# Optimization experiments

Measured on AMD Instinct MI355X. Metric: run time of the kernel, lower is better.

The kernel has to match this reference:

```python
import math
import jax, jax.numpy as jnp
from jax import lax
import numpy as np

D_MODEL = 2048
BATCH = 4
SEQ = 4096
DEPTH = 2

CTX_LEN = 256
GRID_W = 64
NORM_EPS = 1e-6

HY_WIDTH = D_MODEL
HY_EMB = 33
HY_BANDS = (HY_EMB - 1) // 2
HY_FILTER_HIDDEN = 64
HY_FAST_DECAY_PCT = 0.3
HY_SLOW_DECAY_PCT = 1.5
HY_DECAY_TARGET = 1e-2

RET_HEADS = 8
RET_QK_DIM = D_MODEL // RET_HEADS
RET_V_DIM = 2 * D_MODEL // RET_HEADS
RET_QK_WIDTH = RET_HEADS * RET_QK_DIM
RET_V_WIDTH = RET_HEADS * RET_V_DIM
RET_CHUNK = 128
ROPE_BASE = 10000.0

SPLIT_SIZES = (RET_QK_WIDTH, RET_QK_WIDTH, RET_V_WIDTH, RET_V_WIDTH, 3 * HY_WIDTH, HY_WIDTH, 2 * D_MODEL)
IN_WIDTH = sum(SPLIT_SIZES)
ADA_WIDTH = 3 * D_MODEL


def rmsnorm(x, g):
    xf = x.astype(jnp.float32)
    y = xf * lax.rsqrt(jnp.mean(xf * xf, axis=-1, keepdims=True) + NORM_EPS)
    return (y * g.astype(jnp.float32)).astype(x.dtype)


def ada_modulation(cond, ada_w, ada_b):
    mod = jax.nn.silu(cond) @ ada_w + ada_b
    return jnp.split(mod, 3, axis=-1)


def short_conv(u, w, b):
    L = u.shape[1]
    up = jnp.pad(u, ((0, 0), (1, 1), (0, 0)))
    return up[:, 0:L] * w[0] + up[:, 1:L + 1] * w[1] + up[:, 2:L + 2] * w[2] + b


def hyena_filters(L, w1, b1, w2, b2, w3, b3, freq, w_out):
    t = jnp.linspace(0.0, 1.0, L, dtype=jnp.float32)[:, None]
    ang = 2.0 * math.pi * jnp.arange(L, dtype=jnp.float32)[:, None] / L
    f = jnp.linspace(1e-4, HY_BANDS - 1, HY_BANDS, dtype=jnp.float32)[None, :]
    z = jnp.concatenate([t, jnp.cos(f * ang), -jnp.sin(f * ang)], axis=-1).astype(w1.dtype)
    h = jnp.sin(freq * (z @ w1 + b1))
    h = jnp.sin(freq * (h @ w2 + b2))
    h = jnp.sin(freq * (h @ w3 + b3))
    h = (h @ w_out).astype(jnp.float32)
    max_decay = math.log(HY_DECAY_TARGET) / HY_FAST_DECAY_PCT
    min_decay = math.log(HY_DECAY_TARGET) / HY_SLOW_DECAY_PCT
    deltas = jnp.abs(jnp.linspace(min_decay, max_decay, HY_WIDTH, dtype=jnp.float32))
    window = jnp.exp(-t * deltas[None, :])
    return h[:, :HY_WIDTH] * window, h[:, HY_WIDTH:] * window


def fft_long_conv(u, hf, hb):
    L, C = hf.shape
    k = jnp.concatenate([hf, jnp.zeros((1, C), jnp.float32), hb[1:][::-1]], axis=0)
    kf = jnp.fft.rfft(k, n=2 * L, axis=0)
    uf = jnp.fft.rfft(u.astype(jnp.float32), n=2 * L, axis=1)
    y = jnp.fft.irfft(uf * kf[None], n=2 * L, axis=1)[:, :L]
    return y.astype(u.dtype)


def to_heads(u, d):
    B, L, _ = u.shape
    return u.reshape(B, L, RET_HEADS, d).transpose(0, 2, 1, 3).astype(jnp.float32)


def rotary_2d(u, row, col):
    dh = u.shape[-1]
    half, quarter = dh // 2, dh // 4
    inv = 1.0 / (ROPE_BASE ** (jnp.arange(quarter, dtype=jnp.float32) / quarter))

    def rot(part, pos):
        a = pos[:, None] * inv[None, :]
        cos, sin = jnp.cos(a), jnp.sin(a)
        p1, p2 = part[..., :quarter], part[..., quarter:]
        return jnp.concatenate([p1 * cos - p2 * sin, p1 * sin + p2 * cos], axis=-1)

    return jnp.concatenate([rot(u[..., :half], row), rot(u[..., half:], col)], axis=-1)


def retention_scan(q, k, v, log_gamma, s0):
    B, H, L, _ = q.shape
    dv = v.shape[-1]
    n = L // RET_CHUNK

    def chunks(u):
        return u.reshape(B, H, n, RET_CHUNK, u.shape[-1]).transpose(2, 0, 1, 3, 4)

    idx = jnp.arange(RET_CHUNK, dtype=jnp.float32)
    lg = log_gamma.astype(jnp.float32)[:, None]
    diff = idx[:, None] - idx[None, :]
    inner_decay = jnp.where(diff >= 0, jnp.exp(lg[:, :, None] * jnp.maximum(diff, 0.0)), 0.0)
    q_decay = jnp.exp(lg * (idx + 1.0))[:, :, None]
    k_decay = jnp.exp(lg * (RET_CHUNK - 1.0 - idx))[:, :, None]
    chunk_decay = jnp.exp(lg * RET_CHUNK)[:, :, None]

    def step(s, blk):
        qi, ki, vi = blk
        scores = jnp.einsum('bhqd,bhkd->bhqk', qi, ki) * inner_decay
        o = jnp.einsum('bhqk,bhkv->bhqv', scores, vi) + jnp.einsum('bhqd,bhdv->bhqv', qi * q_decay, s)
        s = s * chunk_decay + jnp.einsum('bhkd,bhkv->bhdv', ki * k_decay, vi)
        return s, o

    s, o = lax.scan(step, s0, (chunks(q), chunks(k), chunks(v)))
    return o.transpose(1, 2, 0, 3, 4).reshape(B, H, L, dv), s


def head_rmsnorm(o):
    return o * lax.rsqrt(jnp.mean(o * o, axis=-1, keepdims=True) + NORM_EPS)


def mixer(h, rope_pos, s0_f, s0_b, w_in, conv_w, conv_b, f_w1, f_b1, f_w2, f_b2, f_w3, f_b3,
          f_freq, f_wout, hy_bias, log_decay, w_hy_out, w_ret_out, w_o):
    B, L, _ = h.shape
    points = np.cumsum(SPLIT_SIZES)[:-1].tolist()
    q, k, v, ret_gate, hy_in, hy_gate, merge_gate = jnp.split(h @ w_in, points, axis=-1)

    hf, hb = hyena_filters(L, f_w1, f_b1, f_w2, f_b2, f_w3, f_b3, f_freq, f_wout)
    hv, hx0, hx1 = jnp.split(short_conv(hy_in, conv_w, conv_b), 3, axis=-1)
    hv = hv * hx1
    hv = fft_long_conv(hv, hf, hb) + hy_bias * hv
    hy_y = hv * hx0

    q = to_heads(q, RET_QK_DIM)
    k = to_heads(k, RET_QK_DIM) * (RET_QK_DIM ** -0.5)
    v = to_heads(v, RET_V_DIM)
    if rope_pos is not None:
        q = rotary_2d(q, rope_pos[0], rope_pos[1])
        k = rotary_2d(k, rope_pos[0], rope_pos[1])
    o_f, s_f = retention_scan(q, k, v, log_decay[0], s0_f)
    o_b, s_b = retention_scan(jnp.flip(q, 2), jnp.flip(k, 2), jnp.flip(v, 2), log_decay[1], s0_b)
    o = head_rmsnorm(o_f + jnp.flip(o_b, 2))
    ret_y = o.transpose(0, 2, 1, 3).reshape(B, L, RET_V_WIDTH).astype(h.dtype)

    g_hy, g_ret = jnp.split(merge_gate, 2, axis=-1)
    hy_out = (hy_y * jax.nn.silu(hy_gate)) @ w_hy_out
    ret_out = (ret_y * jax.nn.silu(ret_gate)) @ w_ret_out
    out = (jax.nn.sigmoid(g_hy) * hy_out + jax.nn.sigmoid(g_ret) * ret_out) @ w_o
    return out, s_f, s_b


def context_states(h_ctx, w_in, log_decay):
    kv = h_ctx @ w_in[:, RET_QK_WIDTH:2 * RET_QK_WIDTH + RET_V_WIDTH]
    k, v = jnp.split(kv, [RET_QK_WIDTH], axis=-1)
    k = to_heads(k, RET_QK_DIM) * (RET_QK_DIM ** -0.5)
    v = to_heads(v, RET_V_DIM)
    L = k.shape[2]
    pos = jnp.arange(L, dtype=jnp.float32)
    w_f = jnp.exp(log_decay[0][:, None] * (L - 1.0 - pos))
    w_b = jnp.exp(log_decay[1][:, None] * pos)
    s_f = jnp.einsum('bhld,hl,bhlv->bhdv', k, w_f, v)
    s_b = jnp.einsum('bhld,hl,bhlv->bhdv', k, w_b, v)
    return s_f, s_b


def setup_inputs(seed: int = 0) -> dict:
    key = jax.random.key(seed)
    ks = jax.random.split(key, 24)
    f32 = jnp.float32

    def nrm(k, shape, s):
        return jax.random.normal(k, shape, f32) * s

    base_decay = np.log(-np.log(1.0 - 2.0 ** (-5.0 - np.arange(RET_HEADS)))).astype(np.float32)
    return {
        "x": nrm(ks[0], (BATCH, SEQ, D_MODEL), 1.0),
        "c": nrm(ks[1], (BATCH, D_MODEL), 1.0),
        "ctx": nrm(ks[2], (BATCH, CTX_LEN, D_MODEL), 1.0),
        "c_ctx": nrm(ks[3], (D_MODEL,), 1.0),
        "ln_g": 1.0 + nrm(ks[4], (DEPTH, D_MODEL), 0.02),
        "ada_w": nrm(ks[5], (DEPTH, D_MODEL, ADA_WIDTH), 0.5 * D_MODEL ** -0.5),
        "ada_b": nrm(ks[6], (DEPTH, ADA_WIDTH), 0.02),
        "w_in": nrm(ks[7], (DEPTH, D_MODEL, IN_WIDTH), D_MODEL ** -0.5),
        "hy_conv_w": nrm(ks[8], (DEPTH, 3, 3 * HY_WIDTH), 3.0 ** -0.5),
        "hy_conv_b": nrm(ks[9], (DEPTH, 3 * HY_WIDTH), 0.02),
        "hy_filt_w1": nrm(ks[10], (DEPTH, HY_EMB, HY_FILTER_HIDDEN), HY_EMB ** -0.5),
        "hy_filt_b1": nrm(ks[11], (DEPTH, HY_FILTER_HIDDEN), 0.02),
        "hy_filt_w2": nrm(ks[12], (DEPTH, HY_FILTER_HIDDEN, HY_FILTER_HIDDEN), HY_FILTER_HIDDEN ** -0.5),
        "hy_filt_b2": nrm(ks[13], (DEPTH, HY_FILTER_HIDDEN), 0.02),
        "hy_filt_w3": nrm(ks[14], (DEPTH, HY_FILTER_HIDDEN, HY_FILTER_HIDDEN), HY_FILTER_HIDDEN ** -0.5),
        "hy_filt_b3": nrm(ks[15], (DEPTH, HY_FILTER_HIDDEN), 0.02),
        "hy_filt_freq": 1.0 + nrm(ks[16], (DEPTH, HY_FILTER_HIDDEN), 0.02),
        "hy_filt_wout": nrm(ks[17], (DEPTH, HY_FILTER_HIDDEN, 2 * HY_WIDTH), 0.2 * HY_FILTER_HIDDEN ** -0.5),
        "hy_bias": nrm(ks[18], (DEPTH, HY_WIDTH), 0.1),
        "ret_decay": jnp.asarray(base_decay)[None, None, :] + nrm(ks[19], (DEPTH, 2, RET_HEADS), 0.01),
        "w_hy_out": nrm(ks[20], (DEPTH, HY_WIDTH, D_MODEL), HY_WIDTH ** -0.5),
        "w_ret_out": nrm(ks[21], (DEPTH, RET_V_WIDTH, D_MODEL), RET_V_WIDTH ** -0.5),
        "w_o": nrm(ks[22], (DEPTH, D_MODEL, D_MODEL), D_MODEL ** -0.5),
        "final_g": 1.0 + nrm(ks[23], (D_MODEL,), 0.02),
    }


def reference(x, c, ctx, c_ctx, ln_g, ada_w, ada_b, w_in, hy_conv_w, hy_conv_b, hy_filt_w1,
              hy_filt_b1, hy_filt_w2, hy_filt_b2, hy_filt_w3, hy_filt_b3, hy_filt_freq,
              hy_filt_wout, hy_bias, ret_decay, w_hy_out, w_ret_out, w_o, final_g):
    B, L, _ = x.shape
    rows = L // GRID_W
    row = jnp.repeat(jnp.arange(rows, dtype=jnp.float32), GRID_W)
    col = jnp.tile(jnp.arange(GRID_W, dtype=jnp.float32), rows)
    zero_state = jnp.zeros((B, RET_HEADS, RET_QK_DIM, RET_V_DIM), jnp.float32)

    for i in range(DEPTH):
        log_decay = -jnp.exp(ret_decay[i].astype(jnp.float32))
        mixer_params = (w_in[i], hy_conv_w[i], hy_conv_b[i], hy_filt_w1[i], hy_filt_b1[i],
                        hy_filt_w2[i], hy_filt_b2[i], hy_filt_w3[i], hy_filt_b3[i],
                        hy_filt_freq[i], hy_filt_wout[i], hy_bias[i], log_decay,
                        w_hy_out[i], w_ret_out[i], w_o[i])

        sh_c, sc_c, g_c = ada_modulation(c_ctx[None, None, :], ada_w[i], ada_b[i])
        h_ctx = rmsnorm(ctx, ln_g[i]) * (1.0 + sc_c) + sh_c
        if i < DEPTH - 1:
            out_c, s_ctx_f, s_ctx_b = mixer(h_ctx, None, zero_state, zero_state, *mixer_params)
            ctx_next = ctx + g_c * out_c
        else:
            s_ctx_f, s_ctx_b = context_states(h_ctx, w_in[i], log_decay)
            ctx_next = ctx

        sh, sc, g = ada_modulation(c[:, None, :], ada_w[i], ada_b[i])
        h = rmsnorm(x, ln_g[i]) * (1.0 + sc) + sh
        out, _, _ = mixer(h, (row, col), s_ctx_f, s_ctx_b, *mixer_params)
        x = x + g * out
        ctx = ctx_next

    return rmsnorm(x, final_g)
```

## Files before the change

kernel.hip:

```cpp
#include <hip/hip_runtime.h>
#include <hip/hip_cooperative_groups.h>
#include <cstdio>
namespace cg = cooperative_groups;
#ifndef PROBE
#define PROBE 0
#endif

typedef unsigned short bf16_t;
typedef short bf16x8 __attribute__((ext_vector_type(8)));
typedef float f32x4 __attribute__((ext_vector_type(4)));
typedef float f32x16 __attribute__((ext_vector_type(16)));
typedef unsigned u32x4 __attribute__((ext_vector_type(4)));
typedef unsigned u32x2 __attribute__((ext_vector_type(2)));
typedef short s16x4 __attribute__((ext_vector_type(4)));
#define DI __device__ __forceinline__

DI int otid(int wid) { int t; asm volatile("v_mbcnt_lo_u32_b32 %0, -1, 0\n\tv_mbcnt_hi_u32_b32 %0, -1, %0" : "=v"(t)); return wid * 64 + t; }
DI float wsum(float v, int lane) {
#pragma unroll
  for (int o = 32; o > 0; o >>= 1) v += __int_as_float(__builtin_amdgcn_ds_bpermute((lane ^ o) << 2, __float_as_int(v)));
  return v; }
DI float bf2f(bf16_t u) { return __uint_as_float(((unsigned)u) << 16); }
typedef __bf16 bf16v2 __attribute__((ext_vector_type(2)));
typedef float f32v2 __attribute__((ext_vector_type(2)));
DI unsigned pk2(float lo, float hi) { f32v2 v = {lo, hi}; bf16v2 b = __builtin_convertvector(v, bf16v2); return __builtin_bit_cast(unsigned, b); }
DI bf16_t f2bf(float f) { return (bf16_t)(pk2(f, 0.f) & 0xffffu); }
DI float lo2f(unsigned u) { return __uint_as_float(u << 16); }
DI float hi2f(unsigned u) { return __uint_as_float(u & 0xffff0000u); }
DI float sigmoidf_(float v) { return 1.f / (1.f + __expf(-v)); }
DI float siluf_(float v) { return v / (1.f + __expf(-v)); }

constexpr int DM = 2048, NB = 4, SEQ = 4096, CTXL = 256, NLAT = NB * SEQ, NCTX = NB * CTXL, MT = NLAT + NCTX;
constexpr int INW = 24576, NH = 8, DK = 256, DV = 512, TT = SEQ + CTXL;
constexpr int LOFF = 4128, GLEN = 8320;      constexpr size_t G_LAYER = ((size_t)2048 * 8320 * 2 + 255) & ~(size_t)255;
constexpr int USTR = 6560;

constexpr size_t AL(size_t x) { return (x + 255) & ~(size_t)255; }
constexpr size_t OFF_WTIN = 0;
constexpr size_t OFF_WTHY = OFF_WTIN + AL((size_t)INW * DM * 2);
constexpr size_t OFF_WTRET = OFF_WTHY + AL((size_t)DM * DM * 2);
constexpr size_t OFF_WTO = OFF_WTRET + AL((size_t)DM * 4096 * 2);
constexpr size_t OFF_G = OFF_WTO + AL((size_t)DM * DM * 2);
constexpr size_t OFF_GC = OFF_G + 2 * AL((size_t)DM * GLEN * 2);
constexpr size_t OFF_MOD = OFF_GC + AL((size_t)DM * 512 * 4);
constexpr size_t OFF_H = OFF_MOD + AL((size_t)2 * 5 * 6144 * 4);
constexpr size_t OFF_PQ = OFF_H + AL((size_t)MT * DM * 2);
constexpr size_t OFF_PK = OFF_PQ + AL((size_t)MT * DM * 2);
constexpr size_t OFF_PV = OFF_PK + AL((size_t)MT * DM * 2);
constexpr size_t OFF_PRG = OFF_PV + AL((size_t)MT * 4096 * 2);
constexpr size_t OFF_PHY = OFF_PRG + AL((size_t)MT * 4096 * 2);
constexpr size_t OFF_PHG = OFF_PHY + AL((size_t)MT * 6144 * 2);
constexpr size_t OFF_PMG = OFF_PHG + AL((size_t)MT * DM * 2);
constexpr size_t OFF_KT = OFF_PMG + AL((size_t)MT * 4096 * 2);
constexpr size_t OFF_VT = OFF_KT + AL((size_t)NB * NH * DK * TT * 2);
constexpr size_t OFF_UT = OFF_VT + AL((size_t)NB * NH * DV * TT * 2);
constexpr size_t OFF_UTC = OFF_UT + AL((size_t)DM * NB * SEQ * 2);
constexpr size_t OFF_HV = OFF_UTC + AL((size_t)DM * NB * CTXL * 2);
constexpr size_t OFF_HX0 = OFF_HV + AL((size_t)MT * DM * 2);
constexpr size_t OFF_CTXR = OFF_HX0 + AL((size_t)MT * DM * 2);
constexpr size_t WS_NEED = OFF_CTXR + AL((size_t)NCTX * DM * 4);
constexpr size_t OFF_OF = OFF_KT, OFF_OB = OFF_PHY, OFF_T1 = OFF_PHY + AL((size_t)MT * 4096 * 2);

struct Params {
  const float *x, *c, *ctx, *c_ctx, *ln_g, *ada_w, *ada_b, *w_in, *conv_w, *conv_b, *fw1, *fb1, *fw2, *fb2, *fw3, *fb3, *ffreq, *fwout, *hy_bias, *ret_decay, *w_hy_out, *w_ret_out, *w_o, *final_g;
  float* out;
  unsigned char* ws;
  int wid, pad_;
};

namespace pg8 {
#define PG8_LAS __attribute__((address_space(3)))
constexpr int BM = 256, BK = 64, HALF = 128, HTB = HALF * BK * 2, STAGE_BYTES = 8 * HTB, NXCD = 8, WGM = 8;
__host__ __device__ __forceinline__ int lds_byte(int r, int c) { const int st = (r >> 4) * 2 + (c >> 5), rr = r & 15, cc = c & 31, ob = rr * 64 + cc * 2; return st * 1024 + (ob ^ (((ob >> 9) & 1) << 5)); }
__host__ __device__ __forceinline__ void stage_rc(int b, int& R, int& C) { const int st = b / 1024, sb = b % 1024, swz = sb ^ (((sb >> 9) & 1) << 5); R = (st >> 1) * 16 + swz / 64; C = (st & 1) * 32 + (swz % 64) / 2; }
__host__ __device__ __forceinline__ int perm32(int rho) { const int n = rho >> 4, i = rho & 15; return 8 * (i >> 2) + 4 * n + (i & 3); }
struct Unit { int pm, pn; };
struct Gemm { const bf16_t* A; const bf16_t* Bt; int M, N, K, wid; };
struct Order {
    int nM, nN, nwg, G, c, nx_m, nx_n, x_pn0;
    __device__ void init(int nM_, int nN_, int G_, int c_, int nx_m_, int nx_n_, int x_pn0_) { nM = nM_; nN = nN_; nwg = nM * nN; G = G_; c = c_; nx_m = nx_m_; nx_n = nx_n_; x_pn0 = x_pn0_; }
    __device__ bool next(int i, Unit& u) const {
        const long L = (long)i * G + c;
        if (L >= nwg) { const int e = (int)(L - nwg); if (e >= nx_m * nx_n) return false; u.pm = nM + e % nx_m; u.pn = x_pn0 + e / nx_m; return true; }
        int wgid = (int)L; { const int q = nwg / NXCD, r = nwg % NXCD, xcd = wgid % NXCD, off = wgid / NXCD; wgid = (xcd < r ? xcd * (q + 1) : r * (q + 1) + (xcd - r) * q) + off; }
        const int nig = WGM * nN, gid = wgid / nig, fm = gid * WGM, gsz = (nM - fm) < WGM ? (nM - fm) : WGM;
        u.pm = fm + ((wgid % nig) % gsz); u.pn = (wgid % nig) / gsz; return true;
    }
    __device__ __forceinline__ void a_ready(const Unit&) const {}
    __device__ __forceinline__ void done(const Unit&) const {}
};
template <class Epi, class Sched>
__device__ __forceinline__ void gemm_phase(PG8_LAS unsigned char* lds, const Gemm g, const Sched& S, const Epi& E) {
    const int tid = otid(g.wid), wid = __builtin_amdgcn_readfirstlane(tid >> 6), lane = tid & 63, wr = wid >> 2, wc = wid & 3, fr = lane & 15, fq = lane >> 4;
    const int K = g.K, nt = K / BK;
    unsigned voffA[2], voffB[2];
#pragma unroll
    for (int i = 0; i < 2; ++i) { int R, C; stage_rc(tid * 16 + i * 8192, R, C); const int Rb = Epi::PERM ? ((R & ~31) + perm32(R & 31)) : R;
        voffA[i] = (unsigned)(R * K + C) * 2u; voffB[i] = (unsigned)(Rb * K + C) * 2u; }
    const size_t kstep = (size_t)(BK * 2);
    const size_t hstep = (size_t)HALF * K * 2;
    const size_t tstep = 2 * hstep;
    const unsigned ldsw = (unsigned)wid * 1024u;
    const int aoff = lds_byte(wr * 64 + fr, fq * 8), boff = lds_byte(wc * 32 + fr, fq * 8);
#define PG8_SA(b, h) (((b) * 2 + (h)) * HTB)
#define PG8_SB(b, h) ((4 + (b) * 2 + (h)) * HTB)
#define PG8_STAGE(bufoff, gbase, voff) do { _Pragma("unroll") for (int _i = 0; _i < 2; ++_i) \
        __builtin_amdgcn_global_load_lds((const unsigned*)((const char*)(gbase) + (voff)[_i]), (PG8_LAS unsigned*)(lds + (bufoff) + ldsw + _i * 8192), 16, 0, 0); } while (0)
#define PG8_LDA(dst, b, h) do { _Pragma("unroll") for (int m = 0; m < 4; ++m) _Pragma("unroll") for (int k = 0; k < 2; ++k) dst[m][k] = *(const PG8_LAS bf16x8*)(lds + PG8_SA(b, h) + aoff + m * 2048 + k * 1024); } while (0)
#define PG8_LDB(dst, b, h) do { _Pragma("unroll") for (int n = 0; n < 2; ++n) _Pragma("unroll") for (int k = 0; k < 2; ++k) dst[n][k] = *(const PG8_LAS bf16x8*)(lds + PG8_SB(b, h) + boff + n * 2048 + k * 1024); } while (0)
#define PG8_MMA(ai, bj, At, Bt) do { __builtin_amdgcn_s_setprio(1); _Pragma("unroll") for (int m = 0; m < 4; ++m) _Pragma("unroll") for (int n = 0; n < 2; ++n) _Pragma("unroll") for (int k = 0; k < 2; ++k) \
        acc[ai][bj][m][n] = __builtin_amdgcn_mfma_f32_16x16x32_bf16(Bt[n][k], At[m][k], acc[ai][bj][m][n], 0, 0, 0); __builtin_amdgcn_s_setprio(0); } while (0)
#define PG8_WAIT_V(n) asm volatile("s_waitcnt vmcnt(" #n ")" ::: "memory")
#define PG8_WAIT_L(n) asm volatile("s_waitcnt lgkmcnt(" #n ")" ::: "memory")
#define PG8_BAR __builtin_amdgcn_s_barrier()
#define PG8_SCHED __builtin_amdgcn_sched_barrier(0)
    Unit cur, nxt; int ui = 0;
    if (!S.next(0, cur)) return;
    f32x4 acc[2][2][4][2];
#pragma unroll
    for (int a = 0; a < 2; ++a)
#pragma unroll
        for (int b = 0; b < 2; ++b)
#pragma unroll
            for (int m = 0; m < 4; ++m)
#pragma unroll
                for (int n = 0; n < 2; ++n) acc[a][b][m][n] = (f32x4){0.f, 0.f, 0.f, 0.f};
    bf16x8 At[4][2], B0[2][2], B1[2][2];
    const char* cA = (const char*)g.A + (size_t)cur.pm * tstep; const char* cB = (const char*)g.Bt + (size_t)cur.pn * tstep;
    S.a_ready(cur);
    PG8_STAGE(PG8_SB(0, 0), cB, voffB); PG8_STAGE(PG8_SA(0, 0), cA, voffA); PG8_STAGE(PG8_SB(0, 1), cB + hstep, voffB); PG8_STAGE(PG8_SA(0, 1), cA + hstep, voffA);
    if (wr == 1) PG8_BAR;
    PG8_WAIT_V(4); PG8_BAR;
    PG8_STAGE(PG8_SB(1, 0), cB + kstep, voffB); PG8_STAGE(PG8_SA(1, 0), cA + kstep, voffA); PG8_STAGE(PG8_SB(1, 1), cB + hstep + kstep, voffB);
    PG8_WAIT_V(6); PG8_BAR;
    for (;;) {
        const bool has_next = S.next(ui + 1, nxt);
        const char* nA = has_next ? (const char*)g.A + (size_t)nxt.pm * tstep : cA; const char* nB = has_next ? (const char*)g.Bt + (size_t)nxt.pn * tstep : cB;
        for (int t = 0; t < nt; t += 2) {
            const bool last = (t == nt - 2);
            const char* a1 = cA + (size_t)(t + 1) * kstep;
            const char* a2 = last ? nA : cA + (size_t)(t + 2) * kstep; const char* b2 = last ? nB : cB + (size_t)(t + 2) * kstep;
            const char* a3 = a2 + kstep; const char* b3 = b2 + kstep;
            if (last && has_next) S.a_ready(nxt);
            PG8_LDB(B0, 0, 0); PG8_SCHED; PG8_LDA(At, 0, 0); PG8_STAGE(PG8_SA(1, 1), a1 + hstep, voffA);
            PG8_WAIT_L(8); PG8_BAR; PG8_WAIT_L(0); PG8_MMA(0, 0, At, B0); PG8_BAR; PG8_SCHED;
            PG8_LDB(B1, 0, 1); PG8_STAGE(PG8_SB(0, 0), b2, voffB);
            PG8_BAR; PG8_WAIT_L(0); PG8_MMA(0, 1, At, B1); PG8_BAR;
            PG8_LDA(At, 0, 1); PG8_STAGE(PG8_SA(0, 0), a2, voffA);
            PG8_BAR; PG8_WAIT_L(0); PG8_MMA(1, 0, At, B0); PG8_BAR; PG8_SCHED;
            PG8_STAGE(PG8_SB(0, 1), b2 + hstep, voffB);
            PG8_WAIT_V(6); PG8_BAR; PG8_MMA(1, 1, At, B1); PG8_BAR;
            PG8_LDB(B0, 1, 0); PG8_SCHED; PG8_LDA(At, 1, 0); PG8_STAGE(PG8_SA(0, 1), a2 + hstep, voffA);
            PG8_WAIT_L(8); PG8_BAR; PG8_WAIT_L(0); PG8_MMA(0, 0, At, B0); PG8_BAR; PG8_SCHED;
            PG8_LDB(B1, 1, 1); PG8_STAGE(PG8_SB(1, 0), b3, voffB);
            PG8_BAR; PG8_WAIT_L(0); PG8_MMA(0, 1, At, B1); PG8_BAR;
            PG8_LDA(At, 1, 1); PG8_STAGE(PG8_SA(1, 0), a3, voffA);
            PG8_BAR; PG8_WAIT_L(0); PG8_MMA(1, 0, At, B0); PG8_BAR; PG8_SCHED;
            PG8_STAGE(PG8_SB(1, 1), b3 + hstep, voffB);
            PG8_WAIT_V(6); PG8_BAR; PG8_MMA(1, 1, At, B1); PG8_BAR;
        }
        if constexpr (!Epi::AFTER_DRAIN) { E(acc, cur, wr, wc, fr, fq); S.done(cur); }
        if (!has_next) break;
#pragma unroll
        for (int a = 0; a < 2; ++a)
#pragma unroll
            for (int b = 0; b < 2; ++b)
#pragma unroll
                for (int m = 0; m < 4; ++m)
#pragma unroll
                    for (int n = 0; n < 2; ++n) acc[a][b][m][n] = (f32x4){0.f, 0.f, 0.f, 0.f};
        cur = nxt; cA = nA; cB = nB; ++ui;
    }
    PG8_WAIT_V(0);
    if (wr == 0) PG8_BAR;
    PG8_BAR;
    if constexpr (Epi::AFTER_DRAIN) { E.fused(acc, cur, wr, wc, fr, fq, lds, wid, lane); S.done(cur); }
#undef PG8_SA
#undef PG8_SB
#undef PG8_STAGE
#undef PG8_LDA
#undef PG8_LDB
#undef PG8_MMA

#undef PG8_WAIT_V
#undef PG8_WAIT_L
#undef PG8_BAR
#undef PG8_SCHED
}
}

struct EpiG1 {
  static constexpr bool PERM = true, AFTER_DRAIN = false;
  unsigned char* ws;
  DI void operator()(const f32x4 (&acc)[2][2][4][2], const pg8::Unit& u, int wr, int wc, int fr, int fq) const {
    const int pn = u.pn; size_t off; int ld, c0;
    if (pn < 8) { off = OFF_PQ; ld = 2048; c0 = pn * 256; }
    else if (pn < 16) { off = OFF_PK; ld = 2048; c0 = (pn - 8) * 256; }
    else if (pn < 32) { off = OFF_PV; ld = 4096; c0 = (pn - 16) * 256; }
    else if (pn < 48) { off = OFF_PRG; ld = 4096; c0 = (pn - 32) * 256; }
    else if (pn < 72) { off = OFF_PHY; ld = 6144; c0 = (pn - 48) * 256; }
    else if (pn < 80) { off = OFF_PHG; ld = 2048; c0 = (pn - 72) * 256; }
    else { off = OFF_PMG; ld = 4096; c0 = (pn - 80) * 256; }
    bf16_t* base = (bf16_t*)(ws + off);
    const int row0 = u.pm * 256 + wr * 64 + fr, col0 = c0 + wc * 32 + 8 * fq;
#pragma unroll
    for (int ai = 0; ai < 2; ++ai)
#pragma unroll
      for (int m = 0; m < 4; ++m) { bf16_t* rowp = base + (size_t)(row0 + ai * 128 + m * 16) * ld + col0;
#pragma unroll
        for (int bj = 0; bj < 2; ++bj) { const f32x4 v0 = acc[ai][bj][m][0], v1 = acc[ai][bj][m][1];
          u32x4 o; o[0] = pk2(v0[0], v0[1]); o[1] = pk2(v0[2], v0[3]); o[2] = pk2(v1[0], v1[1]); o[3] = pk2(v1[2], v1[3]);
          *(u32x4*)(rowp + bj * 128) = o; } }
  }
};
template <int SECOND> struct EpiG23 {
  static constexpr bool PERM = true, AFTER_DRAIN = false;
  unsigned char* ws;
  DI void operator()(const f32x4 (&acc)[2][2][4][2], const pg8::Unit& u, int wr, int wc, int fr, int fq) const {
    bf16_t* T1 = (bf16_t*)(ws + OFF_T1); const bf16_t* MG = (const bf16_t*)(ws + OFF_PMG) + (SECOND ? 2048 : 0);
    const int row0 = u.pm * 256 + wr * 64 + fr, col0 = u.pn * 256 + wc * 32 + 8 * fq;
#pragma unroll
// ... 343 lines not shown
  const bf16_t* Ub = Us + (ch * 4 + b) * USTR + 136 * (a_l + 1) + 8 * g;
#define CONV_LDFRAG(dst, n) do { const unsigned* q_ = Gd + 8 * (n); const unsigned d0 = q_[0], d1 = q_[1], d2 = q_[2], d3 = q_[3], d4 = q_[4]; u32x4 r_; \
    r_[0] = __builtin_amdgcn_alignbit(d1, d0, sh); r_[1] = __builtin_amdgcn_alignbit(d2, d1, sh); r_[2] = __builtin_amdgcn_alignbit(d3, d2, sh); r_[3] = __builtin_amdgcn_alignbit(d4, d3, sh); \
    dst = __builtin_bit_cast(bf16x8, r_); } while (0)
  for (int pr = blockIdx.x; pr < 1024; pr += gridDim.x) {
    for (int id = tid; id < 2 * (GLEN / 2); id += 512) { const int cc = id / (GLEN / 2), dw = id % (GLEN / 2);
      unsigned v = ((const unsigned*)(G + (size_t)(pr * 2 + cc) * GLEN))[dw]; const int m = dw * 2;
      if (m < 33 || m > 8223) v &= 0xffff0000u; if (m + 1 < 33 || m + 1 > 8223) v &= 0x0000ffffu;
      ((unsigned*)Gs)[cc * (GLEN / 2) + dw] = v; }
    for (int id = tid; id < 2 * 4 * 512; id += 512) { const int cc = id >> 11, bb = (id >> 9) & 3, s8 = id & 511;
      const u32x4 v = *(const u32x4*)(UT + ((size_t)(pr * 2 + cc) * 4 + bb) * SEQ + s8 * 8); const int sp = 1024 + s8 * 8;
      *(u32x4*)(Us + (cc * 4 + bb) * USTR + sp + 8 * (sp >> 7)) = v; }
    __syncthreads();
    bf16x8 W[8]; f32x16 acc[4];
#pragma unroll
    for (int h = 0; h < 4; ++h)
#pragma unroll
      for (int e = 0; e < 16; ++e) acc[h][e] = 0.f;
    CONV_LDFRAG(W[2], -6); CONV_LDFRAG(W[3], -5); CONV_LDFRAG(W[4], -4); CONV_LDFRAG(W[5], -3); CONV_LDFRAG(W[6], -2); CONV_LDFRAG(W[7], -1);
#pragma unroll 1
    for (int it = 0; it < 39; ++it) {
#pragma unroll
      for (int u = 0; u < 8; ++u) {
        CONV_LDFRAG(W[u], it * 8 + u);
        const bf16x8 bf = *(const bf16x8*)(Ub + 136 * it + 16 * u);
#pragma unroll
        for (int h = 0; h < 4; ++h) acc[h] = __builtin_amdgcn_mfma_f32_32x32x16_bf16(W[(u - 2 * h) & 7], bf, acc[h], 0, 0, 0);
      }
    }
    { bf16_t* yrow = UT + ((size_t)(pr * 2 + ch) * 4 + b) * SEQ + 128 * (8 * q + a_l) + 4 * g;
#pragma unroll
      for (int h = 0; h < 4; ++h)
#pragma unroll
        for (int rq = 0; rq < 4; ++rq) { u32x2 o; o[0] = pk2(acc[h][4 * rq], acc[h][4 * rq + 1]); o[1] = pk2(acc[h][4 * rq + 2], acc[h][4 * rq + 3]); *(u32x2*)(yrow + 32 * h + 8 * rq) = o; } }
    __syncthreads();
  }
#undef CONV_LDFRAG
}

template <int KD> DI f32x16 mma_tile(f32x16 acc, const bf16_t* A, int lda, const bf16_t* B, int ldb, int lane) {
  const int r = lane & 31, g8 = (lane >> 5) * 8; const bf16_t* ap = A + r * lda + g8; const bf16_t* bp = B + r * ldb + g8;
#pragma unroll 4
  for (int k0 = 0; k0 < KD; k0 += 16) acc = __builtin_amdgcn_mfma_f32_32x32x16_bf16(*(const bf16x8*)(ap + k0), *(const bf16x8*)(bp + k0), acc, 0, 0, 0);
  return acc;
}
DI bf16x8 tr_frag(const bf16_t* img, int ld, int lane) {
  const int h = lane >> 5, blk = (lane >> 4) & 1, q = (lane & 15) >> 2, pp = lane & 3;
  const bf16_t* a = img + (8 * h + q) * ld + 16 * blk + 4 * pp;
  const s16x4 r0 = __builtin_amdgcn_ds_read_tr16_b64_v4i16((__attribute__((address_space(3))) s16x4*)a);
  const s16x4 r1 = __builtin_amdgcn_ds_read_tr16_b64_v4i16((__attribute__((address_space(3))) s16x4*)(a + 4 * ld));
  bf16x8 f; f[0] = r0[0]; f[1] = r0[1]; f[2] = r0[2]; f[3] = r0[3]; f[4] = r1[0]; f[5] = r1[1]; f[6] = r1[2]; f[7] = r1[3]; return f;
}
__device__ void phase_ret(const Params& p, int l, unsigned char* shm) {
  constexpr int QS = 264, VS = 144, TS = 72;
  const int tid = otid(p.wid), lane = tid & 63, wid = tid >> 6, g = lane >> 5;
  bf16_t* Qs = (bf16_t*)shm; bf16_t* Ks = Qs + 64 * QS; bf16_t* Vs = Ks + 64 * QS; bf16_t* Ps = Vs + 64 * VS; bf16_t* Sts = Ps + 64 * TS;
  const bf16_t* PQ = (const bf16_t*)(p.ws + OFF_PQ); const bf16_t* PK = (const bf16_t*)(p.ws + OFF_PK); const bf16_t* PV = (const bf16_t*)(p.ws + OFF_PV);
  for (int it0 = blockIdx.x; it0 < 256; it0 += gridDim.x) {
    int it = it0;
    if (gridDim.x == 256) { const int xcd = it0 & 7, idx = it0 >> 3; it = ((xcd + 8 * (idx >> 2)) << 2) | (idx & 3); }
    const int sl = it & 3, dir = (it >> 2) & 1, h = (it >> 3) & 7, b = it >> 6;
    const float lg = -expf(p.ret_decay[(l * 2 + dir) * 8 + h]);
    bf16_t* O = (bf16_t*)(p.ws + (dir ? OFF_OB : OFF_OF));
    for (int i = tid; i < 128 * QS / 2; i += 512) ((unsigned*)Sts)[i] = 0u;
    f32x16 S[4], cross;
#pragma unroll
    for (int x = 0; x < 4; ++x)
#pragma unroll
      for (int e = 0; e < 16; ++e) S[x][e] = 0.f;
#pragma unroll
    for (int e = 0; e < 16; ++e) cross[e] = 0.f;
    const float cd = __expf(lg * 64.f);
    const int tid2 = otid(p.wid), ln2 = tid2 & 63, g2 = ln2 >> 5, w2 = tid2 >> 6;
    float mk[16], dkv[2];
#pragma unroll
    for (int e = 0; e < 2; ++e) { const int tok = (tid2 >> 4) + 32 * e; dkv[e] = __expf(lg * (float)(dir ? tok : 63 - tok)); }
    const int wq = w2 & 3, s_tj = wq >> 1, s_ti = wq & 1;
    const int o_tc = w2 >> 1, o_ti = w2 & 1;
    { const int i = s_ti * 32 + (ln2 & 31);
#pragma unroll
      for (int e = 0; e < 16; ++e) { const int j = s_tj * 32 + (e & 3) + 8 * (e >> 2) + 4 * g2; const int diff = dir ? (j - i) : (i - j); mk[e] = diff >= 0 ? __expf(lg * (float)(dir ? -i : i - 63)) : 0.f; } }
    const int qi = o_ti * 32 + (ln2 & 31);
    const float qd = __expf(lg * (float)(dir ? 64 - qi : qi + 1));
    u32x4 rq[4], rk[4], rv[2];
    const unsigned qo_l = (unsigned)(tid >> 5) * 2048u + (unsigned)(h * 256 + (tid & 31) * 8);
    const unsigned vo_l = (unsigned)(tid >> 4) * 4096u + (unsigned)(h * 512 + sl * 128 + (tid & 15) * 8);
#define RET_CHUNK(step_, isctx_, t0_) do { if ((step_) < 4) { isctx_ = true; t0_ = (dir ? 3 - (step_) : (step_)) * 64; } else { isctx_ = false; const int cn_ = (step_) - 4; t0_ = (dir ? 63 - cn_ : cn_) * 64; } } while (0)
#define RET_LOAD(step_) do { bool ic_; int t0n_; RET_CHUNK(step_, ic_, t0n_); const unsigned rw_ = (unsigned)tok_row(b, t0n_, ic_); \
      _Pragma("unroll") for (int e = 0; e < 4; ++e) { rq[e] = *(const u32x4*)(PQ + (rw_ * 2048u + qo_l + (unsigned)e * 32768u)); rk[e] = *(const u32x4*)(PK + (rw_ * 2048u + qo_l + (unsigned)e * 32768u)); } \
      _Pragma("unroll") for (int e = 0; e < 2; ++e) rv[e] = *(const u32x4*)(PV + (rw_ * 4096u + vo_l + (unsigned)e * 131072u)); } while (0)
    RET_LOAD(0);
#pragma unroll 1
    for (int step = 0; step < 68; ++step) {
      bool isctx; int t0; RET_CHUNK(step, isctx, t0);
      const int row0 = tok_row(b, t0, isctx);
      __syncthreads();
#pragma unroll
      for (int e = 0; e < 4; ++e) { const int row = (tid >> 5) + 16 * e, pc = tid & 31; *(u32x4*)(Qs + row * QS + pc * 8) = rq[e]; *(u32x4*)(Ks + row * QS + pc * 8) = rk[e]; }
#pragma unroll
      for (int e = 0; e < 2; ++e) { u32x4 o;
#pragma unroll
        for (int w = 0; w < 4; ++w) o[w] = pk2(lo2f(rv[e][w]) * dkv[e], hi2f(rv[e][w]) * dkv[e]);
        *(u32x4*)(Vs + ((tid >> 4) + 32 * e) * VS + (tid & 15) * 8) = o; }
      if (step + 1 < 68) RET_LOAD(step + 1);
      __syncthreads();
      if (wid < 4) {
        f32x16 sc;
#pragma unroll
        for (int e = 0; e < 16; ++e) sc[e] = 0.f;
        sc = mma_tile<256>(sc, Ks + s_tj * 32 * QS, QS, Qs + s_ti * 32 * QS, QS, lane);
        const int i = s_ti * 32 + (lane & 31);
#pragma unroll
        for (int r4 = 0; r4 < 4; ++r4) { u32x2 o; o[0] = pk2(sc[4 * r4] * mk[4 * r4], sc[4 * r4 + 1] * mk[4 * r4 + 1]); o[1] = pk2(sc[4 * r4 + 2] * mk[4 * r4 + 2], sc[4 * r4 + 3] * mk[4 * r4 + 3]);
          *(u32x2*)(Ps + i * TS + s_tj * 32 + 8 * r4 + 4 * g) = o; }
      }
#pragma unroll
      for (int e = 0; e < 16; ++e) cross[e] = 0.f;
      cross = mma_tile<256>(cross, Sts + o_tc * 32 * QS, QS, Qs + o_ti * 32 * QS, QS, lane);
      __syncthreads();
      { f32x16 in_;
#pragma unroll
        for (int e = 0; e < 16; ++e) in_[e] = 0.f;
        const bf16_t* pb = Ps + (o_ti * 32 + (lane & 31)) * TS + 8 * g;
#pragma unroll
        for (int ks = 0; ks < 4; ++ks) in_ = __builtin_amdgcn_mfma_f32_32x32x16_bf16(tr_frag(Vs + 16 * ks * VS + 32 * o_tc, VS, lane), *(const bf16x8*)(pb + 16 * ks), in_, 0, 0, 0);
        const unsigned ob = (unsigned)(row0 + qi) * 4096u + (unsigned)(h * 512 + sl * 128 + o_tc * 32 + 4 * g);
#pragma unroll
        for (int r4 = 0; r4 < 4; ++r4) { u32x2 o; o[0] = pk2(in_[4 * r4] + qd * cross[4 * r4], in_[4 * r4 + 1] + qd * cross[4 * r4 + 1]); o[1] = pk2(in_[4 * r4 + 2] + qd * cross[4 * r4 + 2], in_[4 * r4 + 3] + qd * cross[4 * r4 + 3]);
          *(u32x2*)(O + (ob + (unsigned)(8 * r4))) = o; } }
      { bf16x8 ka[4];
#pragma unroll
        for (int ks = 0; ks < 4; ++ks) ka[ks] = tr_frag(Ks + 16 * ks * QS + 32 * wid, QS, lane);
#pragma unroll
        for (int x = 0; x < 4; ++x) {
#pragma unroll
          for (int e = 0; e < 16; ++e) S[x][e] *= cd;
#pragma unroll
          for (int ks = 0; ks < 4; ++ks) S[x] = __builtin_amdgcn_mfma_f32_32x32x16_bf16(ka[ks], tr_frag(Vs + 16 * ks * VS + 32 * x, VS, lane), S[x], 0, 0, 0);
          const int c = x * 32 + (lane & 31);
#pragma unroll
          for (int r4 = 0; r4 < 4; ++r4) { u32x2 o; o[0] = pk2(S[x][4 * r4], S[x][4 * r4 + 1]); o[1] = pk2(S[x][4 * r4 + 2], S[x][4 * r4 + 3]); *(u32x2*)(Sts + c * QS + wid * 32 + 8 * r4 + 4 * g) = o; } } }
    }
    __syncthreads();
  }
#undef RET_CHUNK
#undef RET_LOAD
}

__global__ void __launch_bounds__(512, 2) mega(Params p_in) {
  Params p = p_in; p.wid = __builtin_amdgcn_readfirstlane((int)(threadIdx.x >> 6));
  extern __shared__ __attribute__((aligned(16))) unsigned char shm[];
  cg::grid_group grid = cg::this_grid();
  PG8_LAS unsigned char* lds = (PG8_LAS unsigned char*)shm;
  const bf16_t* H = (const bf16_t*)(p.ws + OFF_H);
#pragma unroll 1
  for (int rep = 0; rep < (PROBE == 1 ? 2 : 1); ++rep) { phase_filters(p, shm); phase_mod(p, shm); }
  grid.sync();
  for (int l = 0; l < 2; ++l) {
#pragma unroll 1
    for (int rep = 0; rep < (PROBE == 1 ? 2 : 1); ++rep) { phase_cvt(p, l, shm); phase_norm(p, l); }
    grid.sync();
    { pg8::Gemm g; g.wid = p.wid; g.A = H; g.Bt = (const bf16_t*)(p.ws + OFF_WTIN); g.M = MT; g.N = INW; g.K = DM;
      pg8::Order S; S.init(64, 96, (int)gridDim.x, (int)blockIdx.x, 4, l == 0 ? 96 : 24, l == 0 ? 0 : 8);
      EpiG1 E; E.ws = p.ws; pg8::gemm_phase<EpiG1, pg8::Order>(lds, g, S, E); }
    grid.sync();
#pragma unroll 1
    for (int rep = 0; rep < (PROBE == 2 ? 2 : 1); ++rep) phase_prep(p, l, shm, rep ? 4 : 7);
    grid.sync();
    phase_conv(p, l, shm); phase_ret(p, l, shm);
    grid.sync();
#pragma unroll 1
    for (int rep = 0; rep < (PROBE == 2 ? 2 : 1); ++rep) phase_post(p, l, shm, rep ? 3 : 7);
    grid.sync();
    { const int nM = (l == 0) ? 68 : 64;
      pg8::Order S; S.init(nM, 8, (int)gridDim.x, (int)blockIdx.x, 0, 0, 0);
      { pg8::Gemm g; g.wid = p.wid; g.A = H; g.Bt = (const bf16_t*)(p.ws + OFF_WTHY); g.M = nM * 256; g.N = DM; g.K = DM; EpiG23<0> E; E.ws = p.ws; pg8::gemm_phase<EpiG23<0>, pg8::Order>(lds, g, S, E); }
      { pg8::Gemm g; g.wid = p.wid; g.A = (const bf16_t*)(p.ws + OFF_OF); g.Bt = (const bf16_t*)(p.ws + OFF_WTRET); g.M = nM * 256; g.N = DM; g.K = 4096; EpiG23<1> E; E.ws = p.ws; pg8::gemm_phase<EpiG23<1>, pg8::Order>(lds, g, S, E); }
      grid.sync();
      { pg8::Gemm g; g.wid = p.wid; g.A = (const bf16_t*)(p.ws + OFF_T1); g.Bt = (const bf16_t*)(p.ws + OFF_WTO); g.M = nM * 256; g.N = DM; g.K = DM;
        EpiG4 E; E.xin = (l == 0) ? p.x : p.out; E.cin = p.ctx; E.xout = p.out; E.cout = (float*)(p.ws + OFF_CTXR); E.mod = (const float*)(p.ws + OFF_MOD) + (size_t)l * 5 * 6144;
        pg8::gemm_phase<EpiG4, pg8::Order>(lds, g, S, E); } }
    grid.sync();
  }
  phase_final(p);
}

extern "C" void kernel_launch(void* const* d_in, const int* in_sizes, int n_in, void* d_out, int out_size, void* d_ws, size_t ws_size, hipStream_t stream) {
  constexpr size_t kDynLds = 162816;
  static int grid_blocks = 0;
  if (!grid_blocks) {
    hipFuncSetAttribute((const void*)mega, hipFuncAttributeMaxDynamicSharedMemorySize, (int)kDynLds);
    int dev = 0, cus = 0, per_cu = 0;
    hipGetDevice(&dev);
    hipDeviceGetAttribute(&cus, hipDeviceAttributeMultiprocessorCount, dev);
    hipOccupancyMaxActiveBlocksPerMultiprocessor(&per_cu, (const void*)mega, 512, kDynLds);
    grid_blocks = cus * (per_cu >= 1 ? 1 : 0);
    if (ws_size < WS_NEED || grid_blocks <= 0) { fprintf(stderr, "workspace %zu < %zu or no occupancy (%d)\n", ws_size, (size_t)WS_NEED, per_cu); grid_blocks = grid_blocks > 0 ? grid_blocks : 256; }
  }
  Params p{};
  p.x = (const float*)d_in[0]; p.c = (const float*)d_in[1]; p.ctx = (const float*)d_in[2]; p.c_ctx = (const float*)d_in[3]; p.ln_g = (const float*)d_in[4];
  p.ada_w = (const float*)d_in[5]; p.ada_b = (const float*)d_in[6]; p.w_in = (const float*)d_in[7]; p.conv_w = (const float*)d_in[8]; p.conv_b = (const float*)d_in[9];
  p.fw1 = (const float*)d_in[10]; p.fb1 = (const float*)d_in[11]; p.fw2 = (const float*)d_in[12]; p.fb2 = (const float*)d_in[13]; p.fw3 = (const float*)d_in[14]; p.fb3 = (const float*)d_in[15];
  p.ffreq = (const float*)d_in[16]; p.fwout = (const float*)d_in[17]; p.hy_bias = (const float*)d_in[18]; p.ret_decay = (const float*)d_in[19];
  p.w_hy_out = (const float*)d_in[20]; p.w_ret_out = (const float*)d_in[21]; p.w_o = (const float*)d_in[22]; p.final_g = (const float*)d_in[23];
  p.out = (float*)d_out; p.ws = (unsigned char*)d_ws;
  void* args[] = {&p};
  hipError_t e = hipLaunchCooperativeKernel((void*)mega, dim3(grid_blocks), dim3(512), args, kDynLds, stream);
  if (e != hipSuccess) fprintf(stderr, "cooperative launch failed: %s (grid %d)\n", hipGetErrorString(e), grid_blocks);
}
```

Measured before the change: 7.611 ms.

## Replace cooperative grid.sync with hierarchical per-XCD atomic barrier

Replaces most cooperative-groups grid syncs with a two-level barrier. Blocks first arrive on a per-XCD counter, then one leader per XCD arrives on a global counter and releases its local group through a generation word. The goal is to cut cross-die atomic traffic and barrier latency between the many phases of the persistent megakernel. It adds a memset before each launch, a spin timeout fallback, and a small LDS area for cached counts, and it also adds extra probe repeat loops. The risk is in correctness of the memory ordering, and the timeout path can break out without a real synchronisation.

```diff
diff --git a/kernel.hip b/kernel.hip
--- a/kernel.hip
+++ b/kernel.hip
@@ -58,7 +58,8 @@
 constexpr size_t OFF_HV = OFF_UTC + AL((size_t)DM * NB * CTXL * 2);
 constexpr size_t OFF_HX0 = OFF_HV + AL((size_t)MT * DM * 2);
 constexpr size_t OFF_CTXR = OFF_HX0 + AL((size_t)MT * DM * 2);
-constexpr size_t WS_NEED = OFF_CTXR + AL((size_t)NCTX * DM * 4);
+constexpr size_t OFF_BAR = OFF_CTXR + AL((size_t)NCTX * DM * 4);
+constexpr size_t WS_NEED = OFF_BAR + AL((size_t)3456 * 4);
 constexpr size_t OFF_OF = OFF_KT, OFF_OB = OFF_PHY, OFF_T1 = OFF_PHY + AL((size_t)MT * 4096 * 2);
 
 struct Params {
@@ -67,6 +68,69 @@
   unsigned char* ws;
   int wid, pad_;
 };
+
+
+#define XB_TMO      128
+#define XB_XCNT(j)  (256  + 64 * (j))
+#define XB_XSUB(j)  (1280 + 64 * (j))
+#define XB_XGEN(j)  (2304 + 64 * (j))
+#define XB_TOP      3328
+#define XB_TOPGEN   3392
+#define XCD_BAR_WORDS 3456
+#define XB_SPIN_CAP (1u << 18)
+#define XLAS __attribute__((address_space(3)))
+DI unsigned xb_ld(unsigned* p)              { return __hip_atomic_load(p, __ATOMIC_RELAXED, __HIP_MEMORY_SCOPE_AGENT); }
+DI unsigned xb_add(unsigned* p, unsigned v) { return __hip_atomic_fetch_add(p, v, __ATOMIC_RELAXED, __HIP_MEMORY_SCOPE_AGENT); }
+DI unsigned xb_xcc_id() { return (unsigned)__builtin_amdgcn_s_getreg((3 << 11) | 20) & 0xFu; }
+#define XB_SPIN(cond, bar) do { unsigned _sp = 0; while (cond) { __builtin_amdgcn_s_sleep(1); \
+    if ((++_sp & 255u) == 0u) { if (xb_ld(&(bar)[XB_TMO])) break; if (_sp > XB_SPIN_CAP) { atomicAdd(&(bar)[XB_TMO], 1u); break; } } } } while (0)
+struct XcdBarrier { unsigned* bar; unsigned x; volatile XLAS unsigned* st; };
+DI XcdBarrier xcd_barrier_post(unsigned* bar, volatile XLAS unsigned* st, bool leader) {
+    XcdBarrier b; b.bar = bar; b.x = xb_xcc_id(); b.st = st;
+    if (leader) (void)xb_add(&bar[XB_XCNT(b.x)], 1u);
+    return b;
+}
+DI void xcd_barrier_complete(unsigned* bar, unsigned x, unsigned& nloc, unsigned& nx) {
+    const unsigned G = gridDim.x * gridDim.y * gridDim.z;
+    unsigned sum, cnt, mine, sp = 0u;
+    for (;;) {
+        sum = 0u; cnt = 0u; mine = 0u;
+#pragma unroll
+        for (unsigned j = 0; j < 16; ++j) { const unsigned c = xb_ld(&bar[XB_XCNT(j)]); sum += c; cnt += (c > 0u) ? 1u : 0u; mine = (j == x) ? c : mine; }
+        if (sum == G) break;
+        __builtin_amdgcn_s_sleep(1);
+        if ((++sp & 255u) == 0u) { if (xb_ld(&bar[XB_TMO])) break; if (sp > XB_SPIN_CAP) { atomicAdd(&bar[XB_TMO], 1u); break; } }
+    }
+    nloc = mine > 0u ? mine : 1u; nx = cnt > 0u ? cnt : 1u;
+}
+DI void xcd_barrier(const XcdBarrier& b, bool leader) {
+    asm volatile("s_waitcnt vmcnt(0)" ::: "memory");
+    __syncthreads();
+    if (leader) {
+        unsigned* bar = b.bar;
+        __builtin_amdgcn_s_waitcnt(0);
+        unsigned nloc = b.st[0], nx = b.st[1];
+        if (nloc == 0u) { xcd_barrier_complete(bar, b.x, nloc, nx); b.st[0] = nloc; b.st[1] = nx; }
+        const unsigned old = xb_add(&bar[XB_XSUB(b.x)], 1u);
+        const unsigned gen = old / nloc;
+        if (old + 1u == (gen + 1u) * nloc) {
+            __builtin_amdgcn_fence(__ATOMIC_RELEASE, "agent");
+            asm volatile("s_waitcnt vmcnt(0)" ::: "memory");
+            const unsigned og = xb_add(&bar[XB_TOP], 1u);
+            const unsigned tg = og / nx;
+            if (og + 1u == (tg + 1u) * nx) xb_add(&bar[XB_TOPGEN], 1u);
+            else XB_SPIN(xb_ld(&bar[XB_TOPGEN]) == tg, bar);
+            __builtin_amdgcn_fence(__ATOMIC_ACQUIRE, "agent");
+            xb_add(&bar[XB_XGEN(b.x)], 1u);
+            asm volatile("s_waitcnt vmcnt(0)" ::: "memory");
+        } else {
+            XB_SPIN(xb_ld(&bar[XB_XGEN(b.x)]) == gen, bar);
+            __builtin_amdgcn_fence(__ATOMIC_ACQUIRE, "agent");
+            asm volatile("s_waitcnt vmcnt(0)" ::: "memory");
+        }
+    }
+    __syncthreads();
+}
 
 namespace pg8 {
 #define PG8_LAS __attribute__((address_space(3)))
@@ -716,6 +780,10 @@
   extern __shared__ __attribute__((aligned(16))) unsigned char shm[];
   cg::grid_group grid = cg::this_grid();
   PG8_LAS unsigned char* lds = (PG8_LAS unsigned char*)shm;
+  volatile XLAS unsigned* xst = (volatile XLAS unsigned*)(lds + 163824);
+  if (otid(p.wid) == 0) { xst[0] = 0u; xst[1] = 0u; }
+  __syncthreads();
+  const XcdBarrier xb = xcd_barrier_post((unsigned*)(p.ws + OFF_BAR), xst, otid(p.wid) == 0);
   const bf16_t* H = (const bf16_t*)(p.ws + OFF_H);
 #pragma unroll 1
   for (int rep = 0; rep < (PROBE == 1 ? 2 : 1); ++rep) { phase_filters(p, shm); phase_mod(p, shm); }
@@ -723,34 +791,39 @@
   for (int l = 0; l < 2; ++l) {
 #pragma unroll 1
     for (int rep = 0; rep < (PROBE == 1 ? 2 : 1); ++rep) { phase_cvt(p, l, shm); phase_norm(p, l); }
-    grid.sync();
+    xcd_barrier(xb, otid(p.wid) == 0);
     { pg8::Gemm g; g.wid = p.wid; g.A = H; g.Bt = (const bf16_t*)(p.ws + OFF_WTIN); g.M = MT; g.N = INW; g.K = DM;
       pg8::Order S; S.init(64, 96, (int)gridDim.x, (int)blockIdx.x, 4, l == 0 ? 96 : 24, l == 0 ? 0 : 8);
       EpiG1 E; E.ws = p.ws; pg8::gemm_phase<EpiG1, pg8::Order>(lds, g, S, E); }
-    grid.sync();
+    xcd_barrier(xb, otid(p.wid) == 0);
 #pragma unroll 1
     for (int rep = 0; rep < (PROBE == 2 ? 2 : 1); ++rep) phase_prep(p, l, shm, rep ? 4 : 7);
-    grid.sync();
-    phase_conv(p, l, shm); phase_ret(p, l, shm);
-    grid.sync();
+    xcd_barrier(xb, otid(p.wid) == 0);
+    phase_conv(p, l, shm);
+#pragma unroll 1
+    for (int rep = 0; rep < (PROBE == 3 ? 2 : 1); ++rep) phase_ret(p, l, shm);
+    xcd_barrier(xb, otid(p.wid) == 0);
 #pragma unroll 1
     for (int rep = 0; rep < (PROBE == 2 ? 2 : 1); ++rep) phase_post(p, l, shm, rep ? 3 : 7);
-    grid.sync();
+    xcd_barrier(xb, otid(p.wid) == 0);
     { const int nM = (l == 0) ? 68 : 64;
       pg8::Order S; S.init(nM, 8, (int)gridDim.x, (int)blockIdx.x, 0, 0, 0);
+#pragma unroll 1
+      for (int rep = 0; rep < (PROBE == 4 ? 2 : 1); ++rep) {
       { pg8::Gemm g; g.wid = p.wid; g.A = H; g.Bt = (const bf16_t*)(p.ws + OFF_WTHY); g.M = nM * 256; g.N = DM; g.K = DM; EpiG23<0> E; E.ws = p.ws; pg8::gemm_phase<EpiG23<0>, pg8::Order>(lds, g, S, E); }
       { pg8::Gemm g; g.wid = p.wid; g.A = (const bf16_t*)(p.ws + OFF_OF); g.Bt = (const bf16_t*)(p.ws + OFF_WTRET); g.M = nM * 256; g.N = DM; g.K = 4096; EpiG23<1> E; E.ws = p.ws; pg8::gemm_phase<EpiG23<1>, pg8::Order>(lds, g, S, E); }
-      grid.sync();
+      }
+      xcd_barrier(xb, otid(p.wid) == 0);
       { pg8::Gemm g; g.wid = p.wid; g.A = (const bf16_t*)(p.ws + OFF_T1); g.Bt = (const bf16_t*)(p.ws + OFF_WTO); g.M = nM * 256; g.N = DM; g.K = DM;
         EpiG4 E; E.xin = (l == 0) ? p.x : p.out; E.cin = p.ctx; E.xout = p.out; E.cout = (float*)(p.ws + OFF_CTXR); E.mod = (const float*)(p.ws + OFF_MOD) + (size_t)l * 5 * 6144;
         pg8::gemm_phase<EpiG4, pg8::Order>(lds, g, S, E); } }
-    grid.sync();
+    xcd_barrier(xb, otid(p.wid) == 0);
   }
   phase_final(p);
 }
 
 extern "C" void kernel_launch(void* const* d_in, const int* in_sizes, int n_in, void* d_out, int out_size, void* d_ws, size_t ws_size, hipStream_t stream) {
-  constexpr size_t kDynLds = 162816;
+  constexpr size_t kDynLds = 163840;
   static int grid_blocks = 0;
   if (!grid_blocks) {
     hipFuncSetAttribute((const void*)mega, hipFuncAttributeMaxDynamicSharedMemorySize, (int)kDynLds);
@@ -769,6 +842,7 @@
   p.w_hy_out = (const float*)d_in[20]; p.w_ret_out = (const float*)d_in[21]; p.w_o = (const float*)d_in[22]; p.final_g = (const float*)d_in[23];
   p.out = (float*)d_out; p.ws = (unsigned char*)d_ws;
   void* args[] = {&p};
+  (void)hipMemsetAsync((unsigned char*)d_ws + OFF_BAR, 0, (size_t)XCD_BAR_WORDS * 4, stream);
   hipError_t e = hipLaunchCooperativeKernel((void*)mega, dim3(grid_blocks), dim3(512), args, kDynLds, stream);
   if (e != hipSuccess) fprintf(stderr, "cooperative launch failed: %s (grid %d)\n", hipGetErrorString(e), grid_blocks);
 }
```

Result: faster. 7.384 ms (-3.0%).
